# Optimization experiments

Hardware: AMD Instinct MI355X
Metric: run time of the kernel (lower is better)

The kernel has to match this reference:

```python
import math
import jax, jax.numpy as jnp
from jax import lax
import numpy as np

D_MODEL = 2048
BATCH = 16
SEQ = 2048
DEPTH = 2

N_META = 16
GRID_W = 64
ROPE_THETA = 10000.0
EPS = 1e-6

RET_HEADS = 8
RET_DK = 64
RET_DV = 128
RET_CHUNK = 128

DIFF_HEADS = 4
DIFF_DH = 128
DIFF_DV = 2 * DIFF_DH
Q_BLOCK = 128

NA_HEADS = 16
NA_DH = 64
NA_WIN_R = 8
NA_WIN_C = 16

RET_OUT_W = RET_HEADS * RET_DV
DIFF_OUT_W = DIFF_HEADS * DIFF_DV
NA_OUT_W = NA_HEADS * NA_DH

D_FF = 5504
CONV_W = 3

IN_SIZES = (
    RET_HEADS * RET_DK, RET_HEADS * RET_DK, RET_HEADS * RET_DV, RET_HEADS * RET_DV,
    2 * DIFF_HEADS * DIFF_DH, 2 * DIFF_HEADS * DIFF_DH, DIFF_HEADS * DIFF_DV,
    NA_HEADS * NA_DH, NA_HEADS * NA_DH, NA_HEADS * NA_DH,
    3 * D_MODEL,
)
IN_WIDTH = sum(IN_SIZES)


f32 = jnp.float32


def rms_norm(x, g):
    xf = x.astype(f32)
    y = xf * lax.rsqrt(jnp.mean(xf * xf, axis=-1, keepdims=True) + EPS)
    return (y * g.astype(f32)).astype(x.dtype)


def rope(x, pos):
    d = x.shape[-1]
    inv = jnp.power(ROPE_THETA, -jnp.arange(0, d, 2, dtype=f32) / d)
    ang = pos.astype(f32)[:, None] * inv[None, :]
    cos, sin = jnp.cos(ang), jnp.sin(ang)
    xf = x.astype(f32)
    x1, x2 = xf[..., : d // 2], xf[..., d // 2:]
    return jnp.concatenate([x1 * cos - x2 * sin, x1 * sin + x2 * cos], axis=-1).astype(x.dtype)


def to_heads(t, n):
    b, l, w = t.shape
    return t.reshape(b, l, n, w // n).transpose(0, 2, 1, 3)


def merge_heads(t):
    b, h, l, d = t.shape
    return t.transpose(0, 2, 1, 3).reshape(b, l, h * d)


def retention_scan(q, k, v, log_gamma, strict):
    b, h, lp, dk = q.shape
    dv = v.shape[-1]
    c = RET_CHUNK
    nc = lp // c
    qc = q.reshape(b, h, nc, c, dk)
    kc = k.reshape(b, h, nc, c, dk)
    vc = v.reshape(b, h, nc, c, dv)
    idx = jnp.arange(c, dtype=f32)
    diff = idx[:, None] - idx[None, :]
    keep = (diff > 0) if strict else (diff >= 0)
    lg = log_gamma[:, None, None]
    dmat = jnp.where(keep[None], jnp.exp(jnp.where(keep, diff, 0.0)[None] * lg), 0.0)
    s = jnp.einsum('bhncd,bhnsd->bhncs', qc, kc) * dmat[None, :, None].astype(q.dtype)
    o_intra = jnp.einsum('bhncs,bhnse->bhnce', s, vc)
    k_dec = jnp.exp((c - 1 - idx)[None, :] * log_gamma[:, None]).astype(q.dtype)
    kv = jnp.einsum('bhncd,bhnce->nbhde', kc * k_dec[None, :, None, :, None], vc).astype(f32)
    chunk_dec = jnp.exp(c * log_gamma)[None, :, None, None]

    def step(state, kv_n):
        return state * chunk_dec + kv_n, state

    _, prev = lax.scan(step, jnp.zeros((b, h, dk, dv), f32), kv)
    q_dec = jnp.exp((idx + 1)[None, :] * log_gamma[:, None]).astype(q.dtype)
    o_inter = jnp.einsum('bhncd,nbhde->bhnce', qc * q_dec[None, :, None, :, None], prev.astype(q.dtype))
    return (o_intra + o_inter).reshape(b, h, lp, dv)


def retention_branch(q, k, v, g, pos, log2_dec_f, log2_dec_b, out_gain):
    q = rope(to_heads(q, RET_HEADS), pos)
    k = rope(to_heads(k, RET_HEADS), pos) * (RET_DK ** -0.5)
    v = to_heads(v, RET_HEADS)
    L = q.shape[2]
    P = (-L) % RET_CHUNK
    lg_f = jnp.log1p(-jnp.exp2(-log2_dec_f.astype(f32)))
    lg_b = jnp.log1p(-jnp.exp2(-log2_dec_b.astype(f32)))
    pad_front = lambda t: jnp.pad(t, ((0, 0), (0, 0), (P, 0), (0, 0)))
    pad_back = lambda t: jnp.pad(t, ((0, 0), (0, 0), (0, P), (0, 0)))
    flip = lambda t: jnp.flip(t, axis=2)
    o_f = retention_scan(pad_front(q), pad_front(k), pad_front(v), lg_f, False)[:, :, P:]
    o_b = flip(retention_scan(pad_back(flip(q)), pad_back(flip(k)), pad_back(flip(v)), lg_b, True)[:, :, :L])
    o = rms_norm(o_f + o_b, out_gain.reshape(RET_HEADS, 1, RET_DV))
    return merge_heads(o) * jax.nn.silu(g)


def diff_branch(q, k, v, pos, q_gain, k_gain, lam_vecs, out_gain, lambda_init):
    b, L, _ = q.shape
    q = q.reshape(b, L, DIFF_HEADS, 2, DIFF_DH).transpose(0, 2, 3, 1, 4)
    k = k.reshape(b, L, DIFF_HEADS, 2, DIFF_DH).transpose(0, 2, 3, 1, 4)
    v = to_heads(v, DIFF_HEADS)
    q = rope(rms_norm(q, q_gain), pos)
    k = rope(rms_norm(k, k_gain), pos)
    lv = lam_vecs.astype(f32)
    lam = jnp.exp(jnp.sum(lv[0] * lv[1])) - jnp.exp(jnp.sum(lv[2] * lv[3])) + lambda_init
    scale = DIFF_DH ** -0.5
    P = (-L) % Q_BLOCK
    nb = (L + P) // Q_BLOCK
    qp = jnp.pad(q, ((0, 0), (0, 0), (0, 0), (0, P), (0, 0)))
    qb = qp.reshape(b, DIFF_HEADS, 2, nb, Q_BLOCK, DIFF_DH).transpose(3, 0, 1, 2, 4, 5)

    def block(qblk):
        s = jnp.einsum('bhiqd,bhikd->bhiqk', qblk, k).astype(f32) * scale
        p = jax.nn.softmax(s, axis=-1)
        a = p[:, :, 0] - lam * p[:, :, 1]
        return jnp.einsum('bhqk,bhke->bhqe', a.astype(v.dtype), v)

    o = lax.map(block, qb)
    o = o.transpose(1, 2, 0, 3, 4).reshape(b, DIFF_HEADS, nb * Q_BLOCK, DIFF_DV)[:, :, :L]
    o = rms_norm(o, out_gain) * (1.0 - lambda_init)
    return merge_heads(o)


def na_branch(q, k, v, q_gain, k_gain, rpb):
    q = rms_norm(to_heads(q, NA_HEADS), q_gain)
    k = rms_norm(to_heads(k, NA_HEADS), k_gain)
    v = to_heads(v, NA_HEADS)
    b, h, L, d = q.shape
    scale = NA_DH ** -0.5
    qm, qr = q[:, :, :N_META], q[:, :, N_META:]
    km, kr = k[:, :, :N_META], k[:, :, N_META:]
    vm, vr = v[:, :, :N_META], v[:, :, N_META:]
    S = qr.shape[2]
    rows = S // GRID_W
    wr = min(NA_WIN_R, rows)
    pm = jax.nn.softmax(jnp.einsum('bhqd,bhkd->bhqk', qm, km).astype(f32) * scale, axis=-1)
    om = jnp.einsum('bhqk,bhkd->bhqd', pm.astype(v.dtype), vm)
    qg = qr.reshape(b, h, rows, GRID_W, d)
    kg = kr.reshape(b, h, rows, GRID_W, d)
    vg = vr.reshape(b, h, rows, GRID_W, d)
    col = jnp.arange(GRID_W)
    cstart = jnp.clip(col - NA_WIN_C // 2, 0, GRID_W - NA_WIN_C)
    col_ok = (col[None, :] >= cstart[:, None]) & (col[None, :] < cstart[:, None] + NA_WIN_C)
    dc_idx = jnp.clip(col[None, :] - col[:, None] + NA_WIN_C - 1, 0, 2 * NA_WIN_C - 2)
    rpb_c = rpb.astype(f32)[:, :, dc_idx]
    bias_c = jnp.where(col_ok[None, None], rpb_c, -1e30)

    def row_block(r):
        rs = jnp.clip(r - wr // 2, 0, rows - wr)
        q_r = lax.dynamic_index_in_dim(qg, r, axis=2, keepdims=False)
        k_b = lax.dynamic_slice_in_dim(kg, rs, wr, axis=2)
        v_b = lax.dynamic_slice_in_dim(vg, rs, wr, axis=2)
        dr_idx = rs + jnp.arange(wr) - r + NA_WIN_R - 1
        bias = jnp.take(bias_c, dr_idx, axis=1).transpose(0, 2, 1, 3)
        s_win = jnp.einsum('bhqd,bhrkd->bhqrk', q_r, k_b).astype(f32) * scale + bias[None]
        s_win = s_win.reshape(b, h, GRID_W, wr * GRID_W)
        s_meta = jnp.einsum('bhqd,bhmd->bhqm', q_r, km).astype(f32) * scale
        p = jax.nn.softmax(jnp.concatenate([s_win, s_meta], axis=-1), axis=-1).astype(v.dtype)
        nw = wr * GRID_W
        return (jnp.einsum('bhqk,bhkd->bhqd', p[..., :nw], v_b.reshape(b, h, nw, d))
                + jnp.einsum('bhqm,bhmd->bhqd', p[..., nw:], vm))

    o_rows = lax.map(row_block, jnp.arange(rows))
    o_real = o_rows.transpose(1, 2, 0, 3, 4).reshape(b, h, S, d)
    return merge_heads(jnp.concatenate([om, o_real], axis=2))


def conv_ffn(h, w_up, conv_w, conv_b, w_down):
    u = h @ w_up
    gate, val = u[..., :D_FF], u[..., D_FF:]
    gp = jnp.pad(gate, ((0, 0), (1, 1), (0, 0)))
    gate = gp[:, :-2] * conv_w[0] + gp[:, 1:-1] * conv_w[1] + gp[:, 2:] * conv_w[2] + conv_b
    return (jax.nn.silu(gate) * val) @ w_down


def setup_inputs(seed: int = 0) -> dict:
    key = jax.random.key(seed)
    ks = jax.random.split(key, 24)
    n = lambda k, shape, s: jax.random.normal(k, shape, f32) * s
    gain = lambda k, shape: 1.0 + 0.02 * jax.random.normal(k, shape, f32)
    base_dec = 5.0 + jnp.arange(RET_HEADS, dtype=f32)
    return {
        "x": n(ks[0], (BATCH, SEQ, D_MODEL), 1.0),
        "meta_tokens": n(ks[1], (N_META, D_MODEL), 1.0),
        "norm_mix": gain(ks[2], (DEPTH, D_MODEL)),
        "w_in": n(ks[3], (DEPTH, D_MODEL, IN_WIDTH), D_MODEL ** -0.5),
        "ret_log2_decay_f": base_dec[None] + 0.1 * jax.random.normal(ks[4], (DEPTH, RET_HEADS), f32),
        "ret_log2_decay_b": base_dec[None] + 0.1 * jax.random.normal(ks[5], (DEPTH, RET_HEADS), f32),
        "ret_out_gain": gain(ks[6], (DEPTH, RET_OUT_W)),
        "diff_q_gain": gain(ks[7], (DEPTH, DIFF_DH)),
        "diff_k_gain": gain(ks[8], (DEPTH, DIFF_DH)),
        "diff_lambda": n(ks[9], (DEPTH, 4, DIFF_DH), 0.1),
        "diff_out_gain": gain(ks[10], (DEPTH, DIFF_DV)),
        "na_q_gain": gain(ks[11], (DEPTH, NA_DH)),
        "na_k_gain": gain(ks[12], (DEPTH, NA_DH)),
        "na_rpb": n(ks[13], (DEPTH, NA_HEADS, 2 * NA_WIN_R - 1, 2 * NA_WIN_C - 1), 0.1),
        "w_br_ret": n(ks[14], (DEPTH, RET_OUT_W, D_MODEL), RET_OUT_W ** -0.5),
        "w_br_diff": n(ks[15], (DEPTH, DIFF_OUT_W, D_MODEL), DIFF_OUT_W ** -0.5),
        "w_br_na": n(ks[16], (DEPTH, NA_OUT_W, D_MODEL), NA_OUT_W ** -0.5),
        "w_out": n(ks[17], (DEPTH, D_MODEL, D_MODEL), D_MODEL ** -0.5),
        "norm_ffn": gain(ks[18], (DEPTH, D_MODEL)),
        "w_up": n(ks[19], (DEPTH, D_MODEL, 2 * D_FF), D_MODEL ** -0.5),
        "ffn_conv_w": n(ks[20], (DEPTH, CONV_W, D_FF), CONV_W ** -0.5),
        "ffn_conv_b": n(ks[21], (DEPTH, D_FF), 0.02),
        "w_down": n(ks[22], (DEPTH, D_FF, D_MODEL), D_FF ** -0.5),
    }


def reference(x, meta_tokens, norm_mix, w_in, ret_log2_decay_f, ret_log2_decay_b, ret_out_gain,
              diff_q_gain, diff_k_gain, diff_lambda, diff_out_gain, na_q_gain, na_k_gain, na_rpb,
              w_br_ret, w_br_diff, w_br_na, w_out, norm_ffn, w_up, ffn_conv_w, ffn_conv_b, w_down):
    b = x.shape[0]
    meta = jnp.broadcast_to(meta_tokens[None].astype(x.dtype), (b, N_META, x.shape[-1]))
    h = jnp.concatenate([meta, x], axis=1)
    L = h.shape[1]
    pos = jnp.arange(L)
    split_pts = np.cumsum(IN_SIZES)[:-1].tolist()
    for l in range(DEPTH):
        lambda_init = 0.8 - 0.6 * math.exp(-0.3 * l)
        u = rms_norm(h, norm_mix[l])
        (rq, rk, rv, rg, dq, dk, dv, nq, nk, nv, gates) = jnp.split(u @ w_in[l], split_pts, axis=-1)
        y_ret = retention_branch(rq, rk, rv, rg, pos, ret_log2_decay_f[l], ret_log2_decay_b[l], ret_out_gain[l])
        y_diff = diff_branch(dq, dk, dv, pos, diff_q_gain[l], diff_k_gain[l], diff_lambda[l],
                             diff_out_gain[l], lambda_init)
        y_na = na_branch(nq, nk, nv, na_q_gain[l], na_k_gain[l], na_rpb[l])
        g_ret, g_diff, g_na = jnp.split(jax.nn.sigmoid(gates), 3, axis=-1)
        merged = (g_ret * (y_ret @ w_br_ret[l]) + g_diff * (y_diff @ w_br_diff[l])
                  + g_na * (y_na @ w_br_na[l]))
        h = h + merged @ w_out[l]
# ... rest of the reference not shown
```

## Files before the change

### kernel.hip

```cpp
#include <hip/hip_runtime.h>
#include <hip/hip_cooperative_groups.h>
#include <cstdio>
#include <cstdint>
namespace cg = cooperative_groups;

#define LAS __attribute__((address_space(3)))
typedef unsigned short bf16_t;
typedef short bf16x8 __attribute__((ext_vector_type(8)));
typedef short bf16x4 __attribute__((ext_vector_type(4)));
typedef float f32x4 __attribute__((ext_vector_type(4)));
typedef unsigned u32x4 __attribute__((ext_vector_type(4)));
typedef unsigned u32x2 __attribute__((ext_vector_type(2)));

constexpr int D = 2048, NBATCH = 16, SEQ = 2048, NMETA = 16, LTOK = 2064;
constexpr int M = 33024;
constexpr int RB = 256;
constexpr int NPROJ = 6144;
constexpr int PP = 2048;
constexpr size_t PBUF = (size_t)M * PP;
constexpr int NVT = 3072;
constexpr int NIN = 15360, DFF = 5504;
constexpr int C_RQ = 0, C_RK = 512, C_RG = 1024, C_DQ = 2048, C_DK = 3072, C_NQ = 4096, C_NK = 5120;
constexpr int V_RET = 0, V_DIFF = 1024, V_NA = 2048;
constexpr float EPS = 1e-6f;
// ... 252 lines not shown
                    gq[m][bj] = *(const u32x4*)(gb + o); pq[m][bj] = first ? (u32x4){0u, 0u, 0u, 0u} : *(const u32x4*)(mgb + o); }
#pragma unroll
            for (int m = 0; m < 4; ++m)
#pragma unroll
                for (int bj = 0; bj < 2; ++bj) { const f32x4 v0 = acc[ai][bj][m][0], v1 = acc[ai][bj][m][1];
                    const unsigned o = lo + (unsigned)(ai * 128 + m * 16) * (D * 2u) + bj * 256u;
                    const u32x4 g = gq[m][bj], p = pq[m][bj];
                    float r[8];
                    r[0] = v0[0] * lo_f(g.x) + lo_f(p.x); r[1] = v0[1] * hi_f(g.x) + hi_f(p.x); r[2] = v0[2] * lo_f(g.y) + lo_f(p.y); r[3] = v0[3] * hi_f(g.y) + hi_f(p.y);
                    r[4] = v1[0] * lo_f(g.z) + lo_f(p.z); r[5] = v1[1] * hi_f(g.z) + hi_f(p.z); r[6] = v1[2] * lo_f(g.w) + lo_f(p.w); r[7] = v1[3] * hi_f(g.w) + hi_f(p.w);
                    u32x4 w; w.x = cvt_pk_bf16(r[0], r[1]); w.y = cvt_pk_bf16(r[2], r[3]); w.z = cvt_pk_bf16(r[4], r[5]); w.w = cvt_pk_bf16(r[6], r[7]);
                    *(u32x4*)(mgb + o) = w; }
            asm volatile("" ::: "memory");
        }
    }
};
struct EpiResid {
    const float* in_real; const float* in_meta; float* out_real; float* out_meta;
    __device__ __forceinline__ void operator()(const f32x4 (&acc)[2][2][4][2], const GUnit& u) const {
        const LaneId L_ = lane_id_fresh(); const int wr = L_.wr, wc = L_.wc, fr = L_.fr, fq = L_.fq;
        const char* ip; char* op;
        if (u.pm == 0) { ip = (const char*)(in_meta + u.pn * 256); op = (char*)(out_meta + u.pn * 256); }
        else { ip = (const char*)(in_real + (size_t)(u.pm - 1) * 256 * D + u.pn * 256); op = (char*)(out_real + (size_t)(u.pm - 1) * 256 * D + u.pn * 256); }
        ip = uniform_ptr(ip); op = uniform_ptr(op);
        const unsigned lo = (unsigned)(wr * 64 + fr) * (D * 4u) + (unsigned)(wc * 32 + 8 * fq) * 4u;
#pragma unroll
        for (int ai = 0; ai < 2; ++ai) {
            f32x4 ra[4][2], rb[4][2];
#pragma unroll
            for (int m = 0; m < 4; ++m)
#pragma unroll
                for (int bj = 0; bj < 2; ++bj) { const unsigned o = lo + (unsigned)(ai * 128 + m * 16) * (D * 4u) + bj * 512u; ra[m][bj] = *(const f32x4*)(ip + o); rb[m][bj] = *(const f32x4*)(ip + (o + 16u)); }
#pragma unroll
            for (int m = 0; m < 4; ++m)
#pragma unroll
                for (int bj = 0; bj < 2; ++bj) { const unsigned o = lo + (unsigned)(ai * 128 + m * 16) * (D * 4u) + bj * 512u;
                    *(f32x4*)(op + o) = ra[m][bj] + acc[ai][bj][m][0]; *(f32x4*)(op + (o + 16u)) = rb[m][bj] + acc[ai][bj][m][1]; }
            asm volatile("" ::: "memory");
        }
    }
};
struct EpiUp {
    bf16_t* Gb; bf16_t* Vb;
    __device__ __forceinline__ void operator()(const f32x4 (&acc)[2][2][4][2], const GUnit& u) const {
        const LaneId L_ = lane_id_fresh(); const int wr = L_.wr, wc = L_.wc, fr = L_.fr, fq = L_.fq;
        const size_t tb = (size_t)u.pm * 256 * DFF + (size_t)u.pn * 128;
        char* gb = uniform_ptr((char*)(Gb + tb)); char* vb = uniform_ptr((char*)(Vb + tb));
        const unsigned lo = (unsigned)(wr * 64 + fr) * (DFF * 2u) + (unsigned)(wc * 32 + 8 * fq) * 2u;
#pragma unroll
        for (int ai = 0; ai < 2; ++ai)
#pragma unroll
            for (int m = 0; m < 4; ++m)
#pragma unroll
                for (int bj = 0; bj < 2; ++bj) { const f32x4 v0 = acc[ai][bj][m][0], v1 = acc[ai][bj][m][1];
                    u32x4 w; w.x = cvt_pk_bf16(v0[0], v0[1]); w.y = cvt_pk_bf16(v0[2], v0[3]); w.z = cvt_pk_bf16(v1[0], v1[1]); w.w = cvt_pk_bf16(v1[2], v1[3]);
                    *(u32x4*)((bj == 0 ? gb : vb) + (lo + (unsigned)(ai * 128 + m * 16) * (DFF * 2u))) = w; }
    }
};

__device__ __forceinline__ void transpose_item(const float* W, int K, int N, bf16_t* WT, int pitch, int kb, int n0, int drow0, LAS float* scr, int lane) {
    const int k0 = 64 * kb;
#pragma unroll 8
    for (int i = 0; i < 32; ++i) { const int kk = 2 * i + (lane >> 5); scr[kk * 33 + (lane & 31)] = W[(size_t)(k0 + kk) * N + n0 + (lane & 31)]; }
    asm volatile("s_waitcnt lgkmcnt(0)" ::: "memory");
    const int c = lane & 7;
#pragma unroll
    for (int j = 0; j < 4; ++j) { const int n = (lane >> 3) + 8 * j; const LAS float* s = scr + (8 * c) * 33 + n;
        u32x4 o; o.x = pk2(s[0 * 33], s[1 * 33]); o.y = pk2(s[2 * 33], s[3 * 33]); o.z = pk2(s[4 * 33], s[5 * 33]); o.w = pk2(s[6 * 33], s[7 * 33]);
        *(u32x4*)(WT + (size_t)(drow0 + n) * pitch + k0 + 8 * c) = o; }
    asm volatile("s_waitcnt lgkmcnt(0)" ::: "memory");
}
__device__ __forceinline__ int remap_in(int n) {
    if (n < 1024) return n;
    if (n < 2048) return NPROJ + V_RET + (n - 1024);
    if (n < 3072) return C_RG + (n - 2048);
    if (n < 5120) return C_DQ + (n - 3072);
    if (n < 6144) return NPROJ + V_DIFF + (n - 5120);
    if (n < 8192) return C_NQ + (n - 6144);
    if (n < 9216) return NPROJ + V_NA + (n - 8192);
    return n;
}
__device__ __forceinline__ int remap_up(int n) { return n < DFF ? (n / 128) * 256 + (n % 128) : ((n - DFF) / 128) * 256 + 128 + ((n - DFF) % 128); }

__device__ __forceinline__ void convert_weights(ParamsCP pp, int layer, LAS unsigned char* lds, int gw, int ngw, int wave, int lane) {
    LAS float* scr = (LAS float*)(lds + wave * 16384);
    unsigned char* wt = pp->ws + WS_WT;
    constexpr int I_IN = (D / 64) * (NIN / 32), I_BR = (1024 / 64) * (D / 32), I_OUT = (D / 64) * (D / 32), I_UP = (D / 64) * (2 * DFF / 32), I_DN = (DFF / 64) * (D / 32);
    constexpr int NITEMS = I_IN + 3 * I_BR + I_OUT + I_UP + I_DN;
    for (int it = gw; it < NITEMS; it += ngw) {
        int r = it;
        if (r < I_IN) { const int nblk = NIN / 32, kb = r / nblk, n0 = 32 * (r % nblk);
            transpose_item(pp->in[3] + (size_t)layer * D * NIN, D, NIN, (bf16_t*)(wt + WT_IN), D, kb, n0, remap_in(n0), scr, lane); continue; }
        r -= I_IN;
        if (r < 3 * I_BR) { const int br = r / I_BR; r -= br * I_BR; const int nblk = D / 32, kb = r / nblk, n0 = 32 * (r % nblk);
            transpose_item(pp->in[14 + br] + (size_t)layer * 1024 * D, 1024, D, (bf16_t*)(wt + WT_BR) + (size_t)br * D * 2048, 2048, kb, n0, n0, scr, lane); continue; }
        r -= 3 * I_BR;
        if (r < I_OUT) { const int nblk = D / 32, kb = r / nblk, n0 = 32 * (r % nblk);
            transpose_item(pp->in[17] + (size_t)layer * D * D, D, D, (bf16_t*)(wt + WT_OUT), D, kb, n0, n0, scr, lane); continue; }
        r -= I_OUT;
        if (r < I_UP) { const int nblk = 2 * DFF / 32, kb = r / nblk, n0 = 32 * (r % nblk);
            transpose_item(pp->in[19] + (size_t)layer * D * 2 * DFF, D, 2 * DFF, (bf16_t*)(wt + WT_UP), D, kb, n0, remap_up(n0), scr, lane); continue; }
        r -= I_UP;
        { const int nblk = D / 32, kb = r / nblk, n0 = 32 * (r % nblk);
            transpose_item(pp->in[22] + (size_t)layer * DFF * D, DFF, D, (bf16_t*)(wt + WT_DOWN), DFF, kb, n0, n0, scr, lane); }
    }
}

__device__ __forceinline__ void norm_row(const float* hrow, const float* g, bf16_t* urow, int lane) {
    const f32x4* xr = (const f32x4*)hrow + lane; const f32x4* gr = (const f32x4*)g + lane;
    f32x4 v[8], gg[8]; float s = 0.f;
#pragma unroll
    for (int j = 0; j < 8; ++j) { v[j] = xr[64 * j]; gg[j] = gr[64 * j]; }
#pragma unroll
    for (int j = 0; j < 8; ++j) s += (v[j].x * v[j].x + v[j].y * v[j].y) + (v[j].z * v[j].z + v[j].w * v[j].w);
    const float rstd = rsqrtf(wave_sum(s) * (1.0f / D) + EPS);
    u32x2* o8 = (u32x2*)urow + lane;
#pragma unroll
    for (int j = 0; j < 8; ++j) { u32x2 w; w.x = pk2(v[j].x * rstd * gg[j].x, v[j].y * rstd * gg[j].y); w.y = pk2(v[j].z * rstd * gg[j].z, v[j].w * rstd * gg[j].w); o8[64 * j] = w; }
}
__device__ __forceinline__ void norm_phase(ParamsCP pp, const float* gain, bool layer0_input, int gw, int ngw, int lane) {
    bf16_t* U = (bf16_t*)(pp->ws + WS_U); const float* hmeta = (const float*)(pp->ws + WS_HMETA);
    for (int m = gw; m < M; m += ngw) {
        const float* hrow;
        if (m < RB) hrow = layer0_input ? pp->in[1] + (size_t)(m & 15) * D : hmeta + (size_t)m * D;
        else hrow = (layer0_input ? pp->in[0] : (const float*)pp->out) + (size_t)(m - RB) * D;
        norm_row(hrow, gain, U + (size_t)m * D, lane);
    }
}

__device__ __forceinline__ void setup_phase(ParamsCP pp, int gtid, int ngt, int gw, int lane) {
    float2* r64 = (float2*)(pp->ws + WS_ROPE64); float2* r128 = (float2*)(pp->ws + WS_ROPE128);
    for (int i = gtid; i < LTOK * 32; i += ngt) { const int pos = i >> 5, f = i & 31; const float inv = powf(10000.0f, -(float)(2 * f) / 64.0f); float s, c; sincosf((float)pos * inv, &s, &c); r64[i] = make_float2(c, s); }
    for (int i = gtid; i < LTOK * 64; i += ngt) { const int pos = i >> 6, f = i & 63; const float inv = powf(10000.0f, -(float)(2 * f) / 128.0f); float s, c; sincosf((float)pos * inv, &s, &c); r128[i] = make_float2(c, s); }
    float* hmeta = (float*)(pp->ws + WS_HMETA);
    for (int i = gtid; i < 256 * D; i += ngt) { const int m = i / D, cidx = i % D; hmeta[i] = pp->in[1][(size_t)(m & 15) * D + cidx]; }
    if (gw < 2) {
        const int l = gw; float* misc = (float*)(pp->ws + WS_MISC) + 16 * l;
        const float* lv = pp->in[9] + (size_t)l * 512;
        float d01 = lv[lane] * lv[128 + lane] + lv[64 + lane] * lv[192 + lane];
        float d23 = lv[256 + lane] * lv[384 + lane] + lv[320 + lane] * lv[448 + lane];
        d01 = wave_sum(d01); d23 = wave_sum(d23);
        const float lam_init = (l == 0) ? 0.2f : 0.35550907f;
        const float lam = expf(d01) - expf(d23) + lam_init;
        const float* qg = pp->in[7] + l * 128; const float* kg = pp->in[8] + l * 128;
        const float gq = wave_max(fmaxf(fabsf(qg[lane]), fabsf(qg[64 + lane]))), gk = wave_max(fmaxf(fabsf(kg[lane]), fabsf(kg[64 + lane])));
        const float dbound = 11.3137085f * gq * gk * 1.02f;
        const float nqg = wave_max(fabsf(pp->in[11][l * 64 + lane])), nkg = wave_max(fabsf(pp->in[12][l * 64 + lane]));
        float rm = 0.f; const float* rpb = pp->in[13] + (size_t)l * 7440;
        for (int i = lane; i < 7440; i += 64) rm = fmaxf(rm, fabsf(rpb[i]));
        rm = wave_max(rm);
        const float nbound = 8.0f * nqg * nkg * 1.02f + rm;
        if (lane == 0) { misc[0] = lam; misc[1] = dbound; misc[2] = nbound; misc[3] = lam_init; }
    }
}

__device__ __forceinline__ void prep_phase(ParamsCP pp, int layer, int gw, int ngw, int lane) {
    bf16_t* PROJ = (bf16_t*)(pp->ws + WS_BIG + BIG_PROJ);
    const float2* r64 = (const float2*)(pp->ws + WS_ROPE64); const float2* r128 = (const float2*)(pp->ws + WS_ROPE128);
    const float* dqg = pp->in[7] + layer * 128; const float* dkg = pp->in[8] + layer * 128;
    const float* nqg = pp->in[11] + layer * 64; const float* nkg = pp->in[12] + layer * 64;
    const int g4 = lane >> 4, l16 = lane & 15, g2 = lane >> 5, l32 = lane & 31;
    const float dq0 = dqg[2 * l32], dq1 = dqg[2 * l32 + 1], dq2 = dqg[64 + 2 * l32], dq3 = dqg[64 + 2 * l32 + 1];
    const float dk0 = dkg[2 * l32], dk1 = dkg[2 * l32 + 1], dk2 = dkg[64 + 2 * l32], dk3 = dkg[64 + 2 * l32 + 1];
    const f32x4 nq4 = *(const f32x4*)(nqg + 4 * l16), nk4 = *(const f32x4*)(nkg + 4 * l16);
    for (int m = gw; m < M; m += ngw) {
        const int pos = m < RB ? (m & 15) : 16 + ((m - RB) & (SEQ - 1));
        bf16_t* row = PROJ + (size_t)m * PP; bf16_t* rowD = row + PBUF; bf16_t* rowN = row + 2 * PBUF;
        const float2 c64a = r64[pos * 32 + 2 * l16], c64b = r64[pos * 32 + 2 * l16 + 1], c128a = r128[pos * 64 + 2 * l32], c128b = r128[pos * 64 + 2 * l32 + 1];
        unsigned r1[4], r2[4], d1[8], d2[8]; u32x2 nn[8];
#pragma unroll
        for (int ps = 0; ps < 4; ++ps) { const int grp = ps * 4 + g4; r1[ps] = *(const unsigned*)(row + grp * 64 + 2 * l16); r2[ps] = *(const unsigned*)(row + grp * 64 + 32 + 2 * l16); }
#pragma unroll
        for (int ps = 0; ps < 8; ++ps) { const int grp = ps * 2 + g2; d1[ps] = *(const unsigned*)(rowD + grp * 128 + 2 * l32); d2[ps] = *(const unsigned*)(rowD + grp * 128 + 64 + 2 * l32); }
#pragma unroll
        for (int ps = 0; ps < 8; ++ps) { const int grp = ps * 4 + g4; nn[ps] = *(const u32x2*)(rowN + grp * 64 + 4 * l16); }
#pragma unroll
        for (int ps = 0; ps < 4; ++ps) { const int grp = ps * 4 + g4; const float sc = grp >= 8 ? 0.125f : 1.0f;
            const float a0 = lo_f(r1[ps]), a1 = hi_f(r1[ps]), b0 = lo_f(r2[ps]), b1 = hi_f(r2[ps]);
            *(unsigned*)(row + grp * 64 + 2 * l16) = pk2((a0 * c64a.x - b0 * c64a.y) * sc, (a1 * c64b.x - b1 * c64b.y) * sc);
            *(unsigned*)(row + grp * 64 + 32 + 2 * l16) = pk2((a0 * c64a.y + b0 * c64a.x) * sc, (a1 * c64b.y + b1 * c64b.x) * sc); }
#pragma unroll
        for (int ps = 0; ps < 8; ++ps) { const int grp = ps * 2 + g2; const bool isk = grp >= 8;
            float a0 = lo_f(d1[ps]), a1 = hi_f(d1[ps]), b0 = lo_f(d2[ps]), b1 = hi_f(d2[ps]);
            float ss = (a0 * a0 + a1 * a1) + (b0 * b0 + b1 * b1);
#pragma unroll
            for (int o = 1; o < 32; o <<= 1) ss += __shfl_xor(ss, o);
            const float rstd = rsqrtf(ss * (1.0f / 128.0f) + EPS);
            a0 *= rstd * (isk ? dk0 : dq0); a1 *= rstd * (isk ? dk1 : dq1); b0 *= rstd * (isk ? dk2 : dq2); b1 *= rstd * (isk ? dk3 : dq3);
            *(unsigned*)(rowD + grp * 128 + 2 * l32) = pk2(a0 * c128a.x - b0 * c128a.y, a1 * c128b.x - b1 * c128b.y);
            *(unsigned*)(rowD + grp * 128 + 64 + 2 * l32) = pk2(a0 * c128a.y + b0 * c128a.x, a1 * c128b.y + b1 * c128b.x); }
#pragma unroll
        for (int ps = 0; ps < 8; ++ps) { const int grp = ps * 4 + g4; const f32x4 gn = grp >= 16 ? nk4 : nq4;
            const float a0 = lo_f(nn[ps].x), a1 = hi_f(nn[ps].x), a2 = lo_f(nn[ps].y), a3 = hi_f(nn[ps].y);
            float ss = (a0 * a0 + a1 * a1) + (a2 * a2 + a3 * a3);
#pragma unroll
            for (int o = 1; o < 16; o <<= 1) ss += __shfl_xor(ss, o);
            const float rstd = rsqrtf(ss * (1.0f / 64.0f) + EPS);
            u32x2 o2; o2.x = pk2(a0 * rstd * gn.x, a1 * rstd * gn.y); o2.y = pk2(a2 * rstd * gn.z, a3 * rstd * gn.w);
            *(u32x2*)(rowN + grp * 64 + 4 * l16) = o2; }
    }
}

__device__ __forceinline__ int act_prev_row(int m) { if (m < RB) return (m & 15) > 0 ? m - 1 : -1; const int s = (m - RB) & (SEQ - 1), b = (m - RB) >> 11; return s > 0 ? m - 1 : b * 16 + 15; }
__device__ __forceinline__ int act_next_row(int m) { if (m < RB) return (m & 15) < 15 ? m + 1 : RB + (m >> 4) * SEQ; const int s = (m - RB) & (SEQ - 1); return s < SEQ - 1 ? m + 1 : -1; }
__device__ __forceinline__ void act_phase(ParamsCP pp, int layer, int gtid, int ngt) {
// ... 438 lines not shown

#define XB_TMO      128
#define XB_XCNT(j)  (256  + 64 * (j))
#define XB_XSUB(j)  (1280 + 64 * (j))
#define XB_XGEN(j)  (2304 + 64 * (j))
#define XB_TOP      3328
#define XB_TOPGEN   3392
#define XCD_BAR_WORDS 3456
#define XB_SPIN_CAP (1u << 18)
constexpr int CW_BAR = 1024;
static_assert((CW_BAR + XCD_BAR_WORDS) * 4 <= (int)CTL_BYTES, "barrier words inside the memset region");
__device__ __forceinline__ unsigned xb_ld(unsigned* p)              { return __hip_atomic_load(p, __ATOMIC_RELAXED, __HIP_MEMORY_SCOPE_AGENT); }
__device__ __forceinline__ unsigned xb_add(unsigned* p, unsigned v) { return __hip_atomic_fetch_add(p, v, __ATOMIC_RELAXED, __HIP_MEMORY_SCOPE_AGENT); }
__device__ __forceinline__ unsigned xb_xcc_id() { return (unsigned)__builtin_amdgcn_s_getreg((3 << 11) | 20) & 0xFu; }
#define XB_SPIN(cond, bar) do { unsigned _sp = 0; while (cond) { __builtin_amdgcn_s_sleep(1); \
    if ((++_sp & 255u) == 0u) { if (xb_ld(&(bar)[XB_TMO])) break; if (_sp > XB_SPIN_CAP) { atomicAdd(&(bar)[XB_TMO], 1u); break; } } } } while (0)
struct XcdBarrier { unsigned* bar; unsigned x; volatile LAS unsigned* st; };
__device__ __forceinline__ XcdBarrier xcd_barrier_post(unsigned* bar, volatile LAS unsigned* st) {
    XcdBarrier b; b.bar = bar; b.x = xb_xcc_id(); b.st = st;
    if (threadIdx.x == 0) (void)xb_add(&bar[XB_XCNT(b.x)], 1u);
    return b;
}
__device__ __forceinline__ void xcd_barrier_complete(unsigned* bar, unsigned x, unsigned& nloc, unsigned& nx) {
    const unsigned G = gridDim.x * gridDim.y * gridDim.z;
    unsigned sum, cnt, mine, sp = 0u;
    for (;;) {
        sum = 0u; cnt = 0u; mine = 0u;
#pragma unroll
        for (unsigned j = 0; j < 16; ++j) { const unsigned c = xb_ld(&bar[XB_XCNT(j)]); sum += c; cnt += (c > 0u) ? 1u : 0u; mine = (j == x) ? c : mine; }
        if (sum == G) break;
        __builtin_amdgcn_s_sleep(1);
        if ((++sp & 255u) == 0u) { if (xb_ld(&bar[XB_TMO])) break; if (sp > XB_SPIN_CAP) { atomicAdd(&bar[XB_TMO], 1u); break; } }
    }
    nloc = mine > 0u ? mine : 1u; nx = cnt > 0u ? cnt : 1u;
}
__device__ __forceinline__ void xcd_barrier(const XcdBarrier& b) {
    asm volatile("s_waitcnt vmcnt(0)" ::: "memory");
    __syncthreads();
    if (threadIdx.x == 0) {
        unsigned* bar = b.bar;
        __builtin_amdgcn_s_waitcnt(0);
        unsigned nloc = b.st[0], nx = b.st[1];
        if (nloc == 0u) { xcd_barrier_complete(bar, b.x, nloc, nx); b.st[0] = nloc; b.st[1] = nx; }
        const unsigned old = xb_add(&bar[XB_XSUB(b.x)], 1u);
        const unsigned gen = old / nloc;
        if (old + 1u == (gen + 1u) * nloc) {
            __builtin_amdgcn_fence(__ATOMIC_RELEASE, "agent");
            asm volatile("s_waitcnt vmcnt(0)" ::: "memory");
            const unsigned og = xb_add(&bar[XB_TOP], 1u);
            const unsigned tg = og / nx;
            if (og + 1u == (tg + 1u) * nx) xb_add(&bar[XB_TOPGEN], 1u);
            else XB_SPIN(xb_ld(&bar[XB_TOPGEN]) == tg, bar);
            __builtin_amdgcn_fence(__ATOMIC_ACQUIRE, "agent");
            xb_add(&bar[XB_XGEN(b.x)], 1u);
            asm volatile("s_waitcnt vmcnt(0)" ::: "memory");
        } else {
            XB_SPIN(xb_ld(&bar[XB_XGEN(b.x)]) == gen, bar);
            __builtin_amdgcn_fence(__ATOMIC_ACQUIRE, "agent");
            asm volatile("s_waitcnt vmcnt(0)" ::: "memory");
        }
    }
    __syncthreads();
}
__global__ void __launch_bounds__(512) fwd_kernel(Params p_unused) {
    extern __shared__ __attribute__((aligned(16))) unsigned char lds_raw[];
    LAS unsigned char* lds = (LAS unsigned char*)lds_raw;
    cg::grid_group grid = cg::this_grid();
    const int G = gridDim.x, blk = blockIdx.x;
    const int ngw = G * 8, ngt = G * 512;
    {
        volatile LAS unsigned* xst = (volatile LAS unsigned*)(lds + 131072 + 64);
        if (threadIdx.x == 0) { xst[0] = 0u; xst[1] = 0u; }
        __syncthreads();
        (void)xcd_barrier_post((unsigned*)(get_params()->ws + WS_CTL) + CW_BAR, xst);
        grid.sync();
    }
#define GRID_SYNC() do { asm volatile("s_waitcnt vmcnt(0) lgkmcnt(0)" ::: "memory"); { XcdBarrier xb_; xb_.bar = (unsigned*)(get_params()->ws + WS_CTL) + CW_BAR; xb_.x = xb_xcc_id(); xb_.st = (volatile LAS unsigned*)(lds + 131072 + 64); xcd_barrier(xb_); } asm volatile("" ::: "memory"); } while (0)
#define FRESH_IDS() int tid = threadIdx.x; asm volatile("" : "+v"(tid)); const int lane = tid & 63, wave = __builtin_amdgcn_readfirstlane(tid >> 6), gw = blk * 8 + wave, gtid = blk * 512 + tid; (void)lane; (void)gw; (void)gtid

    { unsigned* ctl0 = (unsigned*)(get_params()->ws + WS_CTL);
      if (blk == 0 && threadIdx.x < 4) __hip_atomic_store(ctl0 + 64 * threadIdx.x, 0u, __ATOMIC_RELAXED, __HIP_MEMORY_SCOPE_AGENT); }
#pragma unroll 1
    for (int layer = 0; layer < 2; ++layer) {
        { FRESH_IDS(); ParamsCP pp = get_params(); convert_weights(pp, layer, lds, gw, ngw, wave, lane); }
        if (layer == 0) { FRESH_IDS(); ParamsCP pp = get_params(); setup_phase(pp, gtid, ngt, gw, lane); }
        { FRESH_IDS(); ParamsCP pp = get_params(); norm_phase(pp, pp->in[2] + layer * D, layer == 0, gw, ngw, lane); }
        GRID_SYNC();
        { FRESH_IDS(); ParamsCP pp = get_params(); unsigned char* ws = pp->ws;
          SchedIn S{(const char*)(ws + WS_U), (const char*)(ws + WS_WT + WT_IN), G, blk}; EpiIn E{(bf16_t*)(ws + WS_BIG + BIG_PROJ), (bf16_t*)(ws + WS_BIG + BIG_VT), (bf16_t*)(ws + WS_GATEM)}; pg8::gemm_phase(lds, S, E, tid); }
        GRID_SYNC();
        { FRESH_IDS(); ParamsCP pp = get_params(); prep_phase(pp, layer, gw, ngw, lane); }
        GRID_SYNC();
        { FRESH_IDS(); ParamsCP pp = get_params(); mixer_phase(pp, layer, lds, tid); }
        GRID_SYNC();
        { FRESH_IDS(); ParamsCP pp = get_params(); diff_post_phase(pp, layer, gw, ngw, lane); ret_post_phase(pp, layer, gw, ngw, lane); }
        GRID_SYNC();
#pragma unroll 1
        for (int br = 0; br < 3; ++br) {
            { FRESH_IDS(); ParamsCP pp = get_params(); unsigned char* ws = pp->ws;
              SchedPlain S{(const char*)(ws + WS_U), (const char*)(ws + WS_WT + WT_IN + (size_t)(9216 + br * 2048) * 4096), 4096u, 4096u, 32, 128, 8, 1, G, blk};
              EpiGate E{(bf16_t*)(ws + WS_BIG + BIG_GATE)}; pg8::gemm_phase(lds, S, E, tid); }
            GRID_SYNC();
            { FRESH_IDS(); ParamsCP pp = get_params(); unsigned char* ws = pp->ws;
              const size_t yoff = ((size_t)br * PBUF + (br == 0 ? 1024 : 0)) * 2;
              SchedPlain S{(const char*)(ws + WS_BIG + BIG_PROJ + yoff), (const char*)(ws + WS_WT + WT_BR + (size_t)br * 2048 * 4096), 4096u, 4096u, 16, 129, 8, 0, G, blk};
              EpiYM E{(const bf16_t*)(ws + WS_BIG + BIG_GATE), (bf16_t*)(ws + WS_BIG + BIG_MERGED), br == 0 ? 1 : 0, (const bf16_t*)(ws + WS_GATEM) + (size_t)br * 256 * D}; pg8::gemm_phase(lds, S, E, tid); }
            GRID_SYNC();
        }
        { FRESH_IDS(); ParamsCP pp = get_params(); unsigned char* ws = pp->ws; float* hmeta = (float*)(ws + WS_HMETA);
          SchedPlain S{(const char*)(ws + WS_BIG + BIG_MERGED), (const char*)(ws + WS_WT + WT_OUT), 4096u, 4096u, 32, 129, 8, 0, G, blk};
          EpiResid E{layer == 0 ? pp->in[0] : (const float*)pp->out, hmeta, pp->out, hmeta}; pg8::gemm_phase(lds, S, E, tid); }
        GRID_SYNC();
        { FRESH_IDS(); ParamsCP pp = get_params(); norm_phase(pp, pp->in[18] + layer * D, false, gw, ngw, lane); }
        GRID_SYNC();
        { FRESH_IDS(); ParamsCP pp = get_params(); unsigned char* ws = pp->ws;
          SchedPlain S{(const char*)(ws + WS_U), (const char*)(ws + WS_WT + WT_UP), 4096u, 4096u, 32, 129, 43, 0, G, blk};
          EpiUp E{(bf16_t*)(ws + WS_BIG + BIG_G), (bf16_t*)(ws + WS_BIG + BIG_V)}; pg8::gemm_phase(lds, S, E, tid); }
        GRID_SYNC();
        { FRESH_IDS(); ParamsCP pp = get_params(); act_phase(pp, layer, gtid, ngt); }
        GRID_SYNC();
        { FRESH_IDS(); ParamsCP pp = get_params(); unsigned char* ws = pp->ws; float* hmeta = (float*)(ws + WS_HMETA);
          const int skip = layer == 1 ? 1 : 0;
          SchedPlain S{(const char*)(ws + WS_BIG + BIG_V), (const char*)(ws + WS_WT + WT_DOWN), (unsigned)(DFF * 2), (unsigned)(DFF * 2), DFF / 64, 129 - skip, 8, skip, G, blk};
          EpiResid E{(const float*)pp->out, hmeta, pp->out, hmeta}; pg8::gemm_phase(lds, S, E, tid); }
        if (layer == 0) GRID_SYNC();
    }
}

constexpr int LDS_BYTES = 131072 + 4096;
extern "C" void kernel_launch(void* const* d_in, const int* in_sizes, int n_in, void* d_out, int out_size, void* d_ws, size_t ws_size, hipStream_t stream) {
    static int grid = 0;
    if (grid == 0) {
        if (n_in != 23 || ws_size < WS_END) { fprintf(stderr, "kernel_launch: need 23 inputs and >= %zu bytes of workspace (got %d, %zu)\n", (size_t)WS_END, n_in, ws_size); grid = -1; return; }
        int dev = 0, cus = 0, per_cu = 0;
        hipGetDevice(&dev);
        hipDeviceGetAttribute(&cus, hipDeviceAttributeMultiprocessorCount, dev);
        if (hipFuncSetAttribute((const void*)fwd_kernel, hipFuncAttributeMaxDynamicSharedMemorySize, LDS_BYTES) != hipSuccess) { fprintf(stderr, "kernel_launch: hipFuncSetAttribute failed\n"); grid = -1; return; }
        if (hipOccupancyMaxActiveBlocksPerMultiprocessor(&per_cu, (const void*)fwd_kernel, 512, LDS_BYTES) != hipSuccess || per_cu < 1) { fprintf(stderr, "kernel_launch: occupancy query failed (%d)\n", per_cu); per_cu = 1; }
        (void)hipGetLastError();
        grid = cus * per_cu; if (grid > 256) grid = 256;
    }
    if (grid < 0) return;
    hipMemsetAsync((char*)d_ws + WS_CTL, 0, CTL_BYTES, stream);
    Params p{};
    for (int i = 0; i < 23; ++i) p.in[i] = (const float*)d_in[i];
    p.out = (float*)d_out; p.ws = (unsigned char*)d_ws;
    void* args[] = {&p};
    hipError_t e = hipLaunchCooperativeKernel((const void*)fwd_kernel, dim3(grid), dim3(512), args, LDS_BYTES, stream);
    if (e != hipSuccess) fprintf(stderr, "cooperative launch failed: %s (grid %d)\n", hipGetErrorString(e), grid);
}
```

Baseline: 13.52 ms.

## Overlap meta-row GEMM tiles with norm and next-layer weight conversion

The output-projection and down-projection GEMMs now skip the 256-row meta block in the main pass. That meta block is computed by 8 dedicated blocks in a following phase while the remaining blocks run independent work: the FFN RMSNorm of the real-token rows, or most of the layer-1 weight transposition. The layer-1 conversion at the start of the next layer is cut down to just the down-projection weights. This aims to fill idle time from tail tiles and move weight conversion off the critical path, at the cost of extra grid syncs and splitting the norm into two phases.

Measured after the change: 13.41 ms. About the same (-0.8%).

```diff
diff --git a/kernel.hip b/kernel.hip
--- a/kernel.hip
+++ b/kernel.hip
@@ -358,12 +358,14 @@
 }
 __device__ __forceinline__ int remap_up(int n) { return n < DFF ? (n / 128) * 256 + (n % 128) : ((n - DFF) / 128) * 256 + 128 + ((n - DFF) % 128); }
 
-__device__ __forceinline__ void convert_weights(ParamsCP pp, int layer, LAS unsigned char* lds, int gw, int ngw, int wave, int lane) {
+constexpr int CW_I_DN = (DFF / 64) * (D / 32), CW_NITEMS = (D / 64) * (NIN / 32) + 3 * (1024 / 64) * (D / 32) + (D / 64) * (D / 32) + (D / 64) * (2 * DFF / 32) + CW_I_DN;
+__device__ __forceinline__ void convert_weights(ParamsCP pp, int layer, LAS unsigned char* lds, int gw, int ngw, int wave, int lane, int it0 = 0, int it1 = CW_NITEMS) {
     LAS float* scr = (LAS float*)(lds + wave * 16384);
     unsigned char* wt = pp->ws + WS_WT;
     constexpr int I_IN = (D / 64) * (NIN / 32), I_BR = (1024 / 64) * (D / 32), I_OUT = (D / 64) * (D / 32), I_UP = (D / 64) * (2 * DFF / 32), I_DN = (DFF / 64) * (D / 32);
     constexpr int NITEMS = I_IN + 3 * I_BR + I_OUT + I_UP + I_DN;
-    for (int it = gw; it < NITEMS; it += ngw) {
+    static_assert(NITEMS == CW_NITEMS && I_DN == CW_I_DN, "item counts");
+    for (int it = it0 + gw; it < it1; it += ngw) {
         int r = it;
         if (r < I_IN) { const int nblk = NIN / 32, kb = r / nblk, n0 = 32 * (r % nblk);
             transpose_item(pp->in[3] + (size_t)layer * D * NIN, D, NIN, (bf16_t*)(wt + WT_IN), D, kb, n0, remap_in(n0), scr, lane); continue; }
@@ -394,9 +396,9 @@
 #pragma unroll
     for (int j = 0; j < 8; ++j) { u32x2 w; w.x = pk2(v[j].x * rstd * gg[j].x, v[j].y * rstd * gg[j].y); w.y = pk2(v[j].z * rstd * gg[j].z, v[j].w * rstd * gg[j].w); o8[64 * j] = w; }
 }
-__device__ __forceinline__ void norm_phase(ParamsCP pp, const float* gain, bool layer0_input, int gw, int ngw, int lane) {
+__device__ __forceinline__ void norm_phase(ParamsCP pp, const float* gain, bool layer0_input, int gw, int ngw, int lane, int m0 = 0, int m1 = M) {
     bf16_t* U = (bf16_t*)(pp->ws + WS_U); const float* hmeta = (const float*)(pp->ws + WS_HMETA);
-    for (int m = gw; m < M; m += ngw) {
+    for (int m = m0 + gw; m < m1; m += ngw) {
         const float* hrow;
         if (m < RB) hrow = layer0_input ? pp->in[1] + (size_t)(m & 15) * D : hmeta + (size_t)m * D;
         else hrow = (layer0_input ? pp->in[0] : (const float*)pp->out) + (size_t)(m - RB) * D;
@@ -1001,7 +1003,7 @@
       if (blk == 0 && threadIdx.x < 4) __hip_atomic_store(ctl0 + 64 * threadIdx.x, 0u, __ATOMIC_RELAXED, __HIP_MEMORY_SCOPE_AGENT); }
 #pragma unroll 1
     for (int layer = 0; layer < 2; ++layer) {
-        { FRESH_IDS(); ParamsCP pp = get_params(); convert_weights(pp, layer, lds, gw, ngw, wave, lane); }
+        { FRESH_IDS(); ParamsCP pp = get_params(); convert_weights(pp, layer, lds, gw, ngw, wave, lane, layer == 0 ? 0 : CW_NITEMS - CW_I_DN, CW_NITEMS); }
         if (layer == 0) { FRESH_IDS(); ParamsCP pp = get_params(); setup_phase(pp, gtid, ngt, gw, lane); }
         { FRESH_IDS(); ParamsCP pp = get_params(); norm_phase(pp, pp->in[2] + layer * D, layer == 0, gw, ngw, lane); }
         GRID_SYNC();
@@ -1027,10 +1029,15 @@
             GRID_SYNC();
         }
         { FRESH_IDS(); ParamsCP pp = get_params(); unsigned char* ws = pp->ws; float* hmeta = (float*)(ws + WS_HMETA);
-          SchedPlain S{(const char*)(ws + WS_BIG + BIG_MERGED), (const char*)(ws + WS_WT + WT_OUT), 4096u, 4096u, 32, 129, 8, 0, G, blk};
+          SchedPlain S{(const char*)(ws + WS_BIG + BIG_MERGED), (const char*)(ws + WS_WT + WT_OUT), 4096u, 4096u, 32, 128, 8, 1, G, blk};
           EpiResid E{layer == 0 ? pp->in[0] : (const float*)pp->out, hmeta, pp->out, hmeta}; pg8::gemm_phase(lds, S, E, tid); }
         GRID_SYNC();
-        { FRESH_IDS(); ParamsCP pp = get_params(); norm_phase(pp, pp->in[18] + layer * D, false, gw, ngw, lane); }
+        { FRESH_IDS(); ParamsCP pp = get_params(); unsigned char* ws = pp->ws; float* hmeta = (float*)(ws + WS_HMETA);
+          if (blk < 8) { SchedPlain S{(const char*)(ws + WS_BIG + BIG_MERGED), (const char*)(ws + WS_WT + WT_OUT), 4096u, 4096u, 32, 1, 8, 0, 8, blk};
+                         EpiResid E{layer == 0 ? pp->in[0] : (const float*)pp->out, hmeta, pp->out, hmeta}; pg8::gemm_phase(lds, S, E, tid); }
+          else norm_phase(pp, pp->in[18] + layer * D, false, (blk - 8) * 8 + wave, (G - 8) * 8, lane, RB, M); }
+        GRID_SYNC();
+        { FRESH_IDS(); ParamsCP pp = get_params(); norm_phase(pp, pp->in[18] + layer * D, false, gw, ngw, lane, 0, RB); }
         GRID_SYNC();
         { FRESH_IDS(); ParamsCP pp = get_params(); unsigned char* ws = pp->ws;
           SchedPlain S{(const char*)(ws + WS_U), (const char*)(ws + WS_WT + WT_UP), 4096u, 4096u, 32, 129, 43, 0, G, blk};
@@ -1039,10 +1046,16 @@
         { FRESH_IDS(); ParamsCP pp = get_params(); act_phase(pp, layer, gtid, ngt); }
         GRID_SYNC();
         { FRESH_IDS(); ParamsCP pp = get_params(); unsigned char* ws = pp->ws; float* hmeta = (float*)(ws + WS_HMETA);
-          const int skip = layer == 1 ? 1 : 0;
-          SchedPlain S{(const char*)(ws + WS_BIG + BIG_V), (const char*)(ws + WS_WT + WT_DOWN), (unsigned)(DFF * 2), (unsigned)(DFF * 2), DFF / 64, 129 - skip, 8, skip, G, blk};
+          SchedPlain S{(const char*)(ws + WS_BIG + BIG_V), (const char*)(ws + WS_WT + WT_DOWN), (unsigned)(DFF * 2), (unsigned)(DFF * 2), DFF / 64, 128, 8, 1, G, blk};
           EpiResid E{(const float*)pp->out, hmeta, pp->out, hmeta}; pg8::gemm_phase(lds, S, E, tid); }
-        if (layer == 0) GRID_SYNC();
+        if (layer == 0) {
+            GRID_SYNC();
+            { FRESH_IDS(); ParamsCP pp = get_params(); unsigned char* ws = pp->ws; float* hmeta = (float*)(ws + WS_HMETA);
+              if (blk < 8) { SchedPlain S{(const char*)(ws + WS_BIG + BIG_V), (const char*)(ws + WS_WT + WT_DOWN), (unsigned)(DFF * 2), (unsigned)(DFF * 2), DFF / 64, 1, 8, 0, 8, blk};
+                             EpiResid E{(const float*)pp->out, hmeta, pp->out, hmeta}; pg8::gemm_phase(lds, S, E, tid); }
+              else convert_weights(pp, 1, lds, (blk - 8) * 8 + wave, (G - 8) * 8, wave, lane, 0, CW_NITEMS - CW_I_DN); }
+            GRID_SYNC();
+        }
     }
 }
 
```
